# Kernel optimization log

Measured on AMD Instinct MI355X. Metric: run time of the kernel, lower is better.

The kernel has to match this reference:

```python
import math
import jax, jax.numpy as jnp
from jax import lax

D_MODEL = 1024
BATCH = 8
SEQ = 8192
DEPTH = 2
DEC_BATCH = 16
DEC_SEQ = 2048

GRID_W = 64
Q_BLOCK = 128
HEAD_DIM = 64
EPS = 1e-6

HY_WIDTH = 512
HY_ORDER = 2
SHORT_K = 3
FILT_EMB = 33
FILT_ORDER = 64
FILT_INNER = 2
HY_FAST_DECAY = 0.3
HY_SLOW_DECAY = 1.5
HY_TARGET = 1e-2
HY_SHIFT = 0.0

GQA_HEADS = 8
GQA_KV_HEADS = 2
ROPE_THETA = 10000.0

DIFF_HEADS = 4
REL_BUCKETS = 32
REL_MAX_DIST = 128

N_BRANCH = 3
COL_SIZES = (
    (HY_ORDER + 1) * HY_WIDTH,
    HY_WIDTH,
    GQA_HEADS * HEAD_DIM,
    GQA_KV_HEADS * HEAD_DIM,
    GQA_KV_HEADS * HEAD_DIM,
    GQA_HEADS * HEAD_DIM,
    DIFF_HEADS * 2 * HEAD_DIM,
    DIFF_HEADS * 2 * HEAD_DIM,
    DIFF_HEADS * 2 * HEAD_DIM,
    DIFF_HEADS * 2 * HEAD_DIM,
)
IN_COLS = sum(COL_SIZES)
GQA_WIDTH = GQA_HEADS * HEAD_DIM
DIFF_WIDTH = DIFF_HEADS * 2 * HEAD_DIM


def rms_norm(x, g):
    xf = x.astype(jnp.float32)
    y = xf * lax.rsqrt(jnp.mean(xf * xf, axis=-1, keepdims=True) + EPS)
    return (y * g.astype(jnp.float32)).astype(x.dtype)


def split_columns(u):
    parts, start = [], 0
    for size in COL_SIZES:
        parts.append(u[..., start:start + size])
        start += size
    return parts


def axial_rope_tables(L):
    rows = L // GRID_W
    row = jnp.broadcast_to(jnp.arange(rows, dtype=jnp.float32)[:, None], (rows, GRID_W)).reshape(L)
    col = jnp.broadcast_to(jnp.arange(GRID_W, dtype=jnp.float32)[None, :], (rows, GRID_W)).reshape(L)
    n_freq = HEAD_DIM // 4
    inv_freq = ROPE_THETA ** (-jnp.arange(n_freq, dtype=jnp.float32) / n_freq)
    ang = jnp.concatenate([row[:, None] * inv_freq, col[:, None] * inv_freq], axis=-1)
    return jnp.cos(ang), jnp.sin(ang)


def apply_rope(x, cos, sin):
    half = x.shape[-1] // 2
    x1, x2 = x[..., :half], x[..., half:]
    c, s = cos[None, :, None, :], sin[None, :, None, :]
    return jnp.concatenate([x1 * c - x2 * s, x2 * c + x1 * s], axis=-1).astype(x.dtype)


def t5_bucket(rel):
    nb = REL_BUCKETS // 2
    max_exact = nb // 2
    ret = (rel > 0).astype(jnp.int32) * nb
    n = jnp.abs(rel)
    nf = jnp.maximum(n, 1).astype(jnp.float32)
    large = max_exact + (jnp.log(nf / max_exact) / math.log(REL_MAX_DIST / max_exact)
                         * (nb - max_exact)).astype(jnp.int32)
    large = jnp.minimum(large, nb - 1)
    return ret + jnp.where(n < max_exact, n, large)


def hyena_positions(L):
    t01 = jnp.linspace(0.0, 1.0, L, dtype=jnp.float32)[:, None]
    bands = (FILT_EMB - 1) // 2
    w = 2.0 * math.pi * jnp.arange(L, dtype=jnp.float32)[:, None] / L
    f = jnp.linspace(1e-4, bands - 1, bands, dtype=jnp.float32)[None, :]
    z = jnp.concatenate([t01, jnp.cos(f * w), -jnp.sin(f * w)], axis=-1)
    max_decay = math.log(HY_TARGET) / HY_FAST_DECAY
    min_decay = math.log(HY_TARGET) / HY_SLOW_DECAY
    deltas = jnp.linspace(min_decay, max_decay, HY_WIDTH, dtype=jnp.float32)
    window = jnp.exp(-t01 * jnp.abs(deltas)[None, :]) + HY_SHIFT
    return z, window


def centred_short_conv(u, w, b):
    L = u.shape[1]
    pad = SHORT_K // 2
    up = jnp.pad(u, ((0, 0), (pad, pad), (0, 0)))
    out = up[:, 0:L] * w[0]
    for j in range(1, SHORT_K):
        out = out + up[:, j:j + L] * w[j]
    return out + b


def hyena_filter(z, window, w1, b1, w2, b2, wout, freq):
    a = jnp.sin(freq * (z @ w1 + b1))
    for i in range(FILT_INNER):
        a = jnp.sin(freq * (a @ w2[i] + b2[i]))
    hf = (a @ wout).reshape(-1, 2, HY_WIDTH) * window[:, None, :]
    fwd, bwd = hf[:, 0], hf[:, 1]
    return jnp.concatenate([fwd, jnp.zeros_like(fwd[:1]), bwd[:0:-1]], axis=0).astype(jnp.float32)


def bidir_fftconv(u, c):
    L = u.shape[1]
    uf = jnp.fft.rfft(u.astype(jnp.float32), n=2 * L, axis=1)
    cf = jnp.fft.rfft(c, n=2 * L, axis=0)
    y = jnp.fft.irfft(uf * cf[None], n=2 * L, axis=1)[:, :L]
    return y.astype(u.dtype)


def gqa_attention(q, k, v):
    B, L, H, D = q.shape
    G = H // GQA_KV_HEADS
    nb = L // Q_BLOCK
    qb = q.reshape(B, nb, Q_BLOCK, GQA_KV_HEADS, G, D).transpose(1, 0, 2, 3, 4, 5)
    scale = D ** -0.5

    def block(qi):
        s = jnp.einsum('bqkgd,bskd->bkgqs', qi, k).astype(jnp.float32) * scale
        p = jax.nn.softmax(s, axis=-1).astype(v.dtype)
        return jnp.einsum('bkgqs,bskd->bqkgd', p, v)

    o = lax.map(block, qb)
    return o.transpose(1, 0, 2, 3, 4, 5).reshape(B, L, H * D)


def diff_attention(q, k, v, rel_bias, lam, lam_init, subln_g):
    B, L, H, _, D = q.shape
    nb = L // Q_BLOCK
    qb = q.reshape(B, nb, Q_BLOCK, H, 2, D).transpose(1, 0, 2, 3, 4, 5)
    starts = jnp.arange(nb, dtype=jnp.int32) * Q_BLOCK
    kpos = jnp.arange(L, dtype=jnp.int32)
    scale = D ** -0.5

    def block(args):
        qi, q0 = args
        qpos = q0 + jnp.arange(Q_BLOCK, dtype=jnp.int32)
        bucket = t5_bucket(kpos[None, :] - qpos[:, None])
        bias = jnp.take(rel_bias, bucket, axis=0).transpose(2, 0, 1).astype(jnp.float32)
        s = jnp.einsum('bqhcd,bshcd->bhcqs', qi, k).astype(jnp.float32) * scale + bias[None, :, None]
        p = jax.nn.softmax(s, axis=-1)
        a = p[:, :, 0] - lam * p[:, :, 1]
        return jnp.einsum('bhqs,bshe->bqhe', a.astype(v.dtype), v)

    o = lax.map(block, (qb, starts))
    o = o.transpose(1, 0, 2, 3, 4).reshape(B, L, H, 2 * D)
    o = rms_norm(o, subln_g) * (1.0 - lam_init)
    return o.reshape(B, L, H * 2 * D)


def mixer_layer(x, l, p, rope_cos, rope_sin, z, window, rel_bias):
    B, L, _ = x.shape
    h = rms_norm(x, p['norm_g'][l])
    u = h @ p['w_in'][l]
    (hy_u, hy_gate, gq_q, gq_k, gq_v, gq_gate, df_q, df_k, df_v, df_gate) = split_columns(u)

    hy = centred_short_conv(hy_u, p['hy_conv_w'][l], p['hy_conv_b'][l])
    x0, x1, hv = hy[..., :HY_WIDTH], hy[..., HY_WIDTH:2 * HY_WIDTH], hy[..., 2 * HY_WIDTH:]
    filt = hyena_filter(z, window, p['hy_f_w1'][l], p['hy_f_b1'][l], p['hy_f_w2'][l],
                        p['hy_f_b2'][l], p['hy_f_wout'][l], p['hy_f_freq'][l])
    hv = hv * x1
    hv = bidir_fftconv(hv, filt) + hv * p['hy_bias'][l]
    y_hy = (hv * x0) * jax.nn.silu(hy_gate)

    q = gq_q.reshape(B, L, GQA_HEADS, HEAD_DIM)
    k = gq_k.reshape(B, L, GQA_KV_HEADS, HEAD_DIM)
    v = gq_v.reshape(B, L, GQA_KV_HEADS, HEAD_DIM)
    q = apply_rope(rms_norm(q, p['q_norm_g'][l]), rope_cos, rope_sin)
    k = apply_rope(rms_norm(k, p['k_norm_g'][l]), rope_cos, rope_sin)
    y_gq = gqa_attention(q, k, v) * jax.nn.silu(gq_gate)

    dq = df_q.reshape(B, L, DIFF_HEADS, 2, HEAD_DIM)
    dk = df_k.reshape(B, L, DIFF_HEADS, 2, HEAD_DIM)
    dv = df_v.reshape(B, L, DIFF_HEADS, 2 * HEAD_DIM)
    lam_init = 0.8 - 0.6 * math.exp(-0.3 * l)
    lam = (jnp.exp(jnp.sum(p['lam_q1'][l].astype(jnp.float32) * p['lam_k1'][l].astype(jnp.float32)))
           - jnp.exp(jnp.sum(p['lam_q2'][l].astype(jnp.float32) * p['lam_k2'][l].astype(jnp.float32)))
           + lam_init)
    y_df = diff_attention(dq, dk, dv, rel_bias, lam, lam_init, p['diff_subln_g'][l]) * jax.nn.silu(df_gate)

    gates = jax.nn.sigmoid((h @ p['w_merge'][l] + p['b_merge'][l]).astype(jnp.float32))
    gates = gates.reshape(B, L, N_BRANCH, D_MODEL).astype(x.dtype)
    merged = (gates[:, :, 0] * (y_hy @ p['w_branch_hy'][l])
              + gates[:, :, 1] * (y_gq @ p['w_branch_gqa'][l])
              + gates[:, :, 2] * (y_df @ p['w_branch_diff'][l]))
    return merged @ p['w_out'][l]


def encoder_trunk(x, p, rel_bias, final_g):
    L = x.shape[1]
    rope_cos, rope_sin = axial_rope_tables(L)
    z, window = hyena_positions(L)
    for l in range(DEPTH):
        x = x + mixer_layer(x, l, p, rope_cos, rope_sin, z, window, rel_bias)
    return rms_norm(x, final_g)


def setup_inputs(seed: int = 0) -> dict:
    key = jax.random.key(seed)
    ks = iter(list(jax.random.split(key, 40)))

    def nrm(shape, scale):
        return jax.random.normal(next(ks), shape, jnp.float32) * scale

    def gain(shape, base=1.0):
        return base + 0.02 * jax.random.normal(next(ks), shape, jnp.float32)

    d = {}
    d['x_prompt'] = nrm((BATCH, SEQ, D_MODEL), 1.0)
    d['x_sample'] = nrm((DEC_BATCH, DEC_SEQ, D_MODEL), 1.0)
    d['rel_bias'] = nrm((REL_BUCKETS, DIFF_HEADS), 0.5)
    d['norm_g'] = gain((DEPTH, D_MODEL))
    d['w_in'] = nrm((DEPTH, D_MODEL, IN_COLS), D_MODEL ** -0.5)
    d['hy_conv_w'] = nrm((DEPTH, SHORT_K, (HY_ORDER + 1) * HY_WIDTH), SHORT_K ** -0.5)
    d['hy_conv_b'] = nrm((DEPTH, (HY_ORDER + 1) * HY_WIDTH), 0.02)
    d['hy_f_w1'] = nrm((DEPTH, FILT_EMB, FILT_ORDER), FILT_EMB ** -0.5)
    d['hy_f_b1'] = nrm((DEPTH, FILT_ORDER), 0.1)
    d['hy_f_w2'] = nrm((DEPTH, FILT_INNER, FILT_ORDER, FILT_ORDER), FILT_ORDER ** -0.5)
    d['hy_f_b2'] = nrm((DEPTH, FILT_INNER, FILT_ORDER), 0.1)
    d['hy_f_wout'] = nrm((DEPTH, FILT_ORDER, 2 * HY_WIDTH), 0.05 * FILT_ORDER ** -0.5)
    d['hy_f_freq'] = gain((DEPTH, FILT_ORDER))
    d['hy_bias'] = nrm((DEPTH, HY_WIDTH), 1.0)
    d['q_norm_g'] = gain((DEPTH, HEAD_DIM))
    d['k_norm_g'] = gain((DEPTH, HEAD_DIM))
    d['lam_q1'] = nrm((DEPTH, HEAD_DIM), 0.1)
    d['lam_k1'] = nrm((DEPTH, HEAD_DIM), 0.1)
    d['lam_q2'] = nrm((DEPTH, HEAD_DIM), 0.1)
    d['lam_k2'] = nrm((DEPTH, HEAD_DIM), 0.1)
    d['diff_subln_g'] = gain((DEPTH, 2 * HEAD_DIM))
    d['w_branch_hy'] = nrm((DEPTH, HY_WIDTH, D_MODEL), HY_WIDTH ** -0.5)
    d['w_branch_gqa'] = nrm((DEPTH, GQA_WIDTH, D_MODEL), GQA_WIDTH ** -0.5)
    d['w_branch_diff'] = nrm((DEPTH, DIFF_WIDTH, D_MODEL), DIFF_WIDTH ** -0.5)
    d['w_merge'] = nrm((DEPTH, D_MODEL, N_BRANCH * D_MODEL), D_MODEL ** -0.5)
    d['b_merge'] = nrm((DEPTH, N_BRANCH * D_MODEL), 0.02)
    d['w_out'] = nrm((DEPTH, D_MODEL, D_MODEL), D_MODEL ** -0.5)
    d['final_g'] = gain((D_MODEL,))
    return d


def reference(x_prompt, x_sample, rel_bias, norm_g, w_in, hy_conv_w, hy_conv_b, hy_f_w1, hy_f_b1,
              hy_f_w2, hy_f_b2, hy_f_wout, hy_f_freq, hy_bias, q_norm_g, k_norm_g, lam_q1, lam_k1,
              lam_q2, lam_k2, diff_subln_g, w_branch_hy, w_branch_gqa, w_branch_diff, w_merge, b_merge,
              w_out, final_g):
    p = dict(norm_g=norm_g, w_in=w_in, hy_conv_w=hy_conv_w, hy_conv_b=hy_conv_b, hy_f_w1=hy_f_w1,
# ... rest of the reference not shown
```

## Files before the change

### kernel.hip

```cpp
#include <hip/hip_runtime.h>
#include <hip/hip_cooperative_groups.h>
#include <cstdio>
#include <cstdint>
namespace cg = cooperative_groups;
__device__ __forceinline__ int ltid() { int t = (int)threadIdx.x; asm volatile("" : "+v"(t)); return t; }
__device__ __forceinline__ float shx(float v, int o) { const int l = ltid() & 63; return __int_as_float(__builtin_amdgcn_ds_bpermute((l ^ o) << 2, __float_as_int(v))); }
__device__ __forceinline__ int lbid() { int b = (int)blockIdx.x; asm volatile("" : "+s"(b)); return b; }
namespace pg8 {
#define PG8_LAS __attribute__((address_space(3)))
typedef unsigned short bf16_t;
typedef short bf16x8 __attribute__((ext_vector_type(8)));
typedef float f32x4 __attribute__((ext_vector_type(4)));
typedef unsigned u32x4 __attribute__((ext_vector_type(4)));
constexpr int BM = 256, BK = 64, HALF = 128, HTB = HALF * BK * 2  , STAGE_BYTES = 8 * HTB, NXCD = 8, WGM = 8;

__host__ __device__ __forceinline__ int lds_byte(int r, int c) { const int st = (r >> 4) * 2 + (c >> 5), rr = r & 15, cc = c & 31, ob = rr * 64 + cc * 2; return st * 1024 + (ob ^ (((ob >> 9) & 1) << 5)); }
__host__ __device__ __forceinline__ void stage_rc(int b, int& R, int& C) { const int st = b / 1024, sb = b % 1024, swz = sb ^ (((sb >> 9) & 1) << 5); R = (st >> 1) * 16 + swz / 64; C = (st & 1) * 32 + (swz % 64) / 2; }
__host__ __device__ __forceinline__ int perm32(int rho) { const int n = rho >> 4, i = rho & 15; return 8 * (i >> 2) + 4 * n + (i & 3); }

struct Unit { int pm, pn; };
struct Gemm { const bf16_t* A; const bf16_t* Bt; int M, N, K; };

struct StaticOrder {
    int nM, nN, nwg, G, c;
// ... 301 lines not shown
__device__ __forceinline__ unsigned pk2(float lo, float hi) { return f2bf(lo) | (f2bf(hi) << 16); }
__device__ __forceinline__ float silu(float x) { return x * __builtin_amdgcn_rcpf(1.0f + __builtin_amdgcn_exp2f(-LOG2E * x)); }
__device__ __forceinline__ float wave_sum(float v) {
#pragma unroll
    for (int o = 1; o < 64; o <<= 1) v += shx(v, o);
    return v;
}
__device__ __forceinline__ double kd(double v) { asm volatile("" : "+s"(v)); return v; }
__device__ __forceinline__ void sincos_rev(double r, float& s, float& c) {
    r -= __builtin_rint(r);
    const double k = __builtin_rint(r * 4.0);
    const double x = (r - k * 0.25) * kd(6.283185307179586476925);
    const double x2 = x * x;
    double sp = kd(1.0 / 6227020800.0); sp = sp * x2 + kd(-1.0 / 39916800); sp = sp * x2 + kd(1.0 / 362880); sp = sp * x2 + kd(-1.0 / 5040); sp = sp * x2 + kd(1.0 / 120); sp = sp * x2 + kd(-1.0 / 6); sp = sp * x2 + 1.0; sp *= x;
    double cp = kd(-1.0 / 87178291200.0); cp = cp * x2 + kd(1.0 / 479001600.0); cp = cp * x2 + kd(-1.0 / 3628800); cp = cp * x2 + kd(1.0 / 40320); cp = cp * x2 + kd(-1.0 / 720); cp = cp * x2 + kd(1.0 / 24); cp = cp * x2 + (-0.5); cp = cp * x2 + 1.0;
    const int q = ((int)k) & 3;
    const float sf = (float)sp, cf = (float)cp;
    s = (q == 0) ? sf : (q == 1) ? cf : (q == 2) ? -sf : -cf;
    c = (q == 0) ? cf : (q == 1) ? -sf : (q == 2) ? -cf : sf;
}
__device__ __forceinline__ float sin_acc(float x) { float s, c; sincos_rev((double)x * 0.15915494309189533577, s, c); return s; }

__device__ __forceinline__ void transpose_item(const float* W, int K, int N, bf16* WT, int row_off, LAS float* scr, int item, int lane) {
    const int nblk = N / 32, kb = item / nblk, nb = item % nblk, k0 = 64 * kb, n0 = 32 * nb;
#pragma unroll 8
    for (int i = 0; i < 32; ++i) { const int kk = 2 * i + (lane >> 5); scr[kk * 33 + (lane & 31)] = W[(size_t)(k0 + kk) * N + n0 + (lane & 31)]; }
    asm volatile("s_waitcnt lgkmcnt(0)" ::: "memory");
    const int c = lane & 7;
#pragma unroll
    for (int j = 0; j < 4; ++j) { const int n = (lane >> 3) + 8 * j; const LAS float* s = scr + (8 * c) * 33 + n;
        u32x4 o; o.x = pk2(s[0 * 33], s[1 * 33]); o.y = pk2(s[2 * 33], s[3 * 33]); o.z = pk2(s[4 * 33], s[5 * 33]); o.w = pk2(s[6 * 33], s[7 * 33]);
        *(u32x4*)(WT + (size_t)(row_off + n0 + n) * K + k0 + 8 * c) = o; }
    asm volatile("s_waitcnt lgkmcnt(0)" ::: "memory");
}

__device__ __forceinline__ f32x2 cmul(f32x2 a, f32x2 b) { return (f32x2){a.x * b.x - a.y * b.y, a.x * b.y + a.y * b.x}; }
__device__ __forceinline__ f32x2 cmulc(f32x2 a, f32x2 b) { return (f32x2){a.x * b.x + a.y * b.y, a.y * b.x - a.x * b.y}; }
__device__ __forceinline__ f32x2 cconj(f32x2 a) { return (f32x2){a.x, -a.y}; }
template <int LOG4> __device__ __forceinline__ int digitrev(int k) { unsigned x = __builtin_bitreverse32((unsigned)k) >> (32 - 2 * LOG4); return (int)(((x & 0x55555555u) << 1) | ((x >> 1) & 0x55555555u)); }
__device__ __forceinline__ unsigned cvtpk(float lo, float hi);
#define PADI(i) ((i) + ((i) >> 4))
#define W16C 0.92387953251128674f
#define W16S 0.38268343236508977f
#define W16H 0.70710678118654752f
__device__ __forceinline__ f32x2 w16(int m) { return m == 0 ? (f32x2){1.f, 0.f} : m == 1 ? (f32x2){W16C, -W16S} : m == 2 ? (f32x2){W16H, -W16H} : m == 3 ? (f32x2){W16S, -W16C} : m == 4 ? (f32x2){0.f, -1.f} : m == 6 ? (f32x2){-W16H, -W16H} : (f32x2){-W16C, W16S}; }
__device__ __forceinline__ void bfly_fwd(f32x2& a0, f32x2& a1, f32x2& a2, f32x2& a3) {
    const f32x2 t0 = a0 + a2, t1 = a0 - a2, t2 = a1 + a3, t3 = a1 - a3;
    a0 = t0 + t2; a2 = t0 - t2; a1 = (f32x2){t1.x + t3.y, t1.y - t3.x}; a3 = (f32x2){t1.x - t3.y, t1.y + t3.x};
}
__device__ __forceinline__ void bfly_inv(f32x2& b0, f32x2& b1, f32x2& b2, f32x2& b3) {
    const f32x2 t0 = b0 + b2, t1 = b0 - b2, t2 = b1 + b3, t3 = b1 - b3;
    b0 = t0 + t2; b2 = t0 - t2; b1 = (f32x2){t1.x - t3.y, t1.y + t3.x}; b3 = (f32x2){t1.x + t3.y, t1.y - t3.x};
}
template <int LOG4, int BATCH = 1, int PS0 = 0> __device__ __forceinline__ void fft_fwd(LAS f32x2* buf, const f32x2* __restrict__ tw, int tid) {
    constexpr int N = 1 << (2 * LOG4), TWS = 16384 / N;
    constexpr int NPAD = N + N / 16, NLEV = LOG4 - 2, NP16 = NLEV / 2;
#pragma unroll 1
    for (int ps = PS0; ps < NP16; ++ps) {
        const int lq4 = 2 * (LOG4 - 2 * ps) - 2, lq16 = lq4 - 2, q4 = 1 << lq4, q16 = 1 << lq16, tsA = TWS << (4 * ps), tsB = tsA << 2;
        constexpr int TOT = BATCH * N / 16, IT = (TOT + NT - 1) / NT;
#pragma unroll
        for (int i = 0; i < IT; ++i) { const int jg = tid + i * NT; if (TOT % NT != 0 && jg >= TOT) break; const int bo = (jg >> (2 * LOG4 - 4)) * NPAD, j = jg & (N / 16 - 1);
            const int blk = j >> lq16, jj = j & (q16 - 1), base = (blk << (lq4 + 2)) + jj;
            f32x2 wa[4], wb = tw[jj * tsB];
#pragma unroll
            for (int b = 0; b < 4; ++b) wa[b] = tw[(jj + b * q16) * tsA];
            f32x2 e[4][4];
#pragma unroll
            for (int a = 0; a < 4; ++a)
#pragma unroll
                for (int b = 0; b < 4; ++b) e[a][b] = buf[bo + PADI(base + b * q16 + a * q4)];
#pragma unroll
            for (int b = 0; b < 4; ++b) { bfly_fwd(e[0][b], e[1][b], e[2][b], e[3][b]); const f32x2 w2 = cmul(wa[b], wa[b]), w3 = cmul(w2, wa[b]); e[1][b] = cmul(e[1][b], wa[b]); e[2][b] = cmul(e[2][b], w2); e[3][b] = cmul(e[3][b], w3); }
            { const f32x2 w2 = cmul(wb, wb), w3 = cmul(w2, wb);
#pragma unroll
              for (int a = 0; a < 4; ++a) { bfly_fwd(e[a][0], e[a][1], e[a][2], e[a][3]); e[a][1] = cmul(e[a][1], wb); e[a][2] = cmul(e[a][2], w2); e[a][3] = cmul(e[a][3], w3); } }
#pragma unroll
            for (int a = 0; a < 4; ++a)
#pragma unroll
                for (int b = 0; b < 4; ++b) buf[bo + PADI(base + b * q16 + a * q4)] = e[a][b];
        }
        __syncthreads();
    }
#pragma unroll 1
    for (int pass = 2 * NP16; pass < NLEV; ++pass) {
        const int lq = 2 * (LOG4 - pass) - 2, q4 = 1 << lq, n = q4 << 2, tstep = TWS << (2 * pass);
        constexpr int IT = BATCH * N / 4 / NT;
        f32x2 wl[IT];
#pragma unroll
        for (int i = 0; i < IT; ++i) wl[i] = tw[((tid + i * NT) & (q4 - 1)) * tstep];
#pragma unroll
        for (int i = 0; i < IT; ++i) { const int jg = tid + i * NT, bo = (jg >> (2 * LOG4 - 2)) * NPAD, j = jg & (N / 4 - 1);
            const int blk = j >> lq, jj = j & (q4 - 1), base = blk * n + jj;
            const int i0 = bo + PADI(base), i1 = bo + PADI(base + q4), i2 = bo + PADI(base + 2 * q4), i3 = bo + PADI(base + 3 * q4);
            const f32x2 w1 = wl[i];
            f32x2 a0 = buf[i0], a1 = buf[i1], a2 = buf[i2], a3 = buf[i3];
            bfly_fwd(a0, a1, a2, a3);
            const f32x2 w2 = cmul(w1, w1), w3 = cmul(w2, w1);
            buf[i0] = a0; buf[i1] = cmul(a1, w1); buf[i2] = cmul(a2, w2); buf[i3] = cmul(a3, w3);
        }
        __syncthreads();
    }
#pragma unroll 1
    for (int b = tid; b < BATCH * N / 16; b += NT) {
        LAS f32x2* xb = buf + 17 * b; f32x2 x[16];
#pragma unroll
        for (int e = 0; e < 16; ++e) x[e] = xb[e];
#pragma unroll
        for (int jj = 0; jj < 4; ++jj) { bfly_fwd(x[jj], x[jj + 4], x[jj + 8], x[jj + 12]); if (jj) { x[jj + 4] = cmul(x[jj + 4], w16(jj)); x[jj + 8] = cmul(x[jj + 8], w16(2 * jj)); x[jj + 12] = cmul(x[jj + 12], w16(3 * jj)); } }
#pragma unroll
        for (int q = 0; q < 4; ++q) bfly_fwd(x[4 * q], x[4 * q + 1], x[4 * q + 2], x[4 * q + 3]);
#pragma unroll
        for (int e = 0; e < 16; ++e) xb[e] = x[e];
    }
    __syncthreads();
}
template <int LOG4, int BATCH = 1, int PS0 = 0> __device__ __forceinline__ void fft_inv(LAS f32x2* buf, const f32x2* __restrict__ tw, int tid) {
    constexpr int N = 1 << (2 * LOG4), TWS = 16384 / N;
#pragma unroll 1
    for (int b = tid; b < BATCH * N / 16; b += NT) {
        LAS f32x2* xb = buf + 17 * b; f32x2 x[16];
#pragma unroll
        for (int e = 0; e < 16; ++e) x[e] = xb[e];
#pragma unroll
        for (int q = 0; q < 4; ++q) bfly_inv(x[4 * q], x[4 * q + 1], x[4 * q + 2], x[4 * q + 3]);
#pragma unroll
        for (int jj = 0; jj < 4; ++jj) { if (jj) { x[jj + 4] = cmulc(x[jj + 4], w16(jj)); x[jj + 8] = cmulc(x[jj + 8], w16(2 * jj)); x[jj + 12] = cmulc(x[jj + 12], w16(3 * jj)); } bfly_inv(x[jj], x[jj + 4], x[jj + 8], x[jj + 12]); }
#pragma unroll
        for (int e = 0; e < 16; ++e) xb[e] = x[e];
    }
    __syncthreads();
    constexpr int NPAD = N + N / 16, NLEV = LOG4 - 2, NP16 = NLEV / 2;
#pragma unroll 1
    for (int pass = NLEV - 1; pass >= 2 * NP16; --pass) {
        const int lq = 2 * (LOG4 - pass) - 2, q4 = 1 << lq, n = q4 << 2, tstep = TWS << (2 * pass);
        constexpr int IT = BATCH * N / 4 / NT;
        f32x2 wl[IT];
#pragma unroll
        for (int i = 0; i < IT; ++i) wl[i] = tw[((tid + i * NT) & (q4 - 1)) * tstep];
#pragma unroll
        for (int i = 0; i < IT; ++i) { const int jg = tid + i * NT, bo = (jg >> (2 * LOG4 - 2)) * NPAD, j = jg & (N / 4 - 1);
            const int blk = j >> lq, jj = j & (q4 - 1), base = blk * n + jj;
            const int i0 = bo + PADI(base), i1 = bo + PADI(base + q4), i2 = bo + PADI(base + 2 * q4), i3 = bo + PADI(base + 3 * q4);
            const f32x2 w1 = wl[i];
            const f32x2 w2 = cmul(w1, w1), w3 = cmul(w2, w1);
            f32x2 b0 = buf[i0], b1 = cmulc(buf[i1], w1), b2 = cmulc(buf[i2], w2), b3 = cmulc(buf[i3], w3);
            bfly_inv(b0, b1, b2, b3);
            buf[i0] = b0; buf[i1] = b1; buf[i2] = b2; buf[i3] = b3;
        }
        __syncthreads();
    }
#pragma unroll 1
    for (int ps = NP16 - 1; ps >= PS0; --ps) {
        const int lq4 = 2 * (LOG4 - 2 * ps) - 2, lq16 = lq4 - 2, q4 = 1 << lq4, q16 = 1 << lq16, tsA = TWS << (4 * ps), tsB = tsA << 2;
        constexpr int TOT = BATCH * N / 16, IT = (TOT + NT - 1) / NT;
#pragma unroll
        for (int i = 0; i < IT; ++i) { const int jg = tid + i * NT; if (TOT % NT != 0 && jg >= TOT) break; const int bo = (jg >> (2 * LOG4 - 4)) * NPAD, j = jg & (N / 16 - 1);
            const int blk = j >> lq16, jj = j & (q16 - 1), base = (blk << (lq4 + 2)) + jj;
            f32x2 wa[4], wb = tw[jj * tsB];
#pragma unroll
            for (int b = 0; b < 4; ++b) wa[b] = tw[(jj + b * q16) * tsA];
            f32x2 e[4][4];
#pragma unroll
            for (int a = 0; a < 4; ++a)
#pragma unroll
                for (int b = 0; b < 4; ++b) e[a][b] = buf[bo + PADI(base + b * q16 + a * q4)];
            { const f32x2 w2 = cmul(wb, wb), w3 = cmul(w2, wb);
#pragma unroll
              for (int a = 0; a < 4; ++a) { e[a][1] = cmulc(e[a][1], wb); e[a][2] = cmulc(e[a][2], w2); e[a][3] = cmulc(e[a][3], w3); bfly_inv(e[a][0], e[a][1], e[a][2], e[a][3]); } }
#pragma unroll
            for (int b = 0; b < 4; ++b) { const f32x2 w2 = cmul(wa[b], wa[b]), w3 = cmul(w2, wa[b]); e[1][b] = cmulc(e[1][b], wa[b]); e[2][b] = cmulc(e[2][b], w2); e[3][b] = cmulc(e[3][b], w3); bfly_inv(e[0][b], e[1][b], e[2][b], e[3][b]); }
#pragma unroll
            for (int a = 0; a < 4; ++a)
#pragma unroll
                for (int b = 0; b < 4; ++b) buf[bo + PADI(base + b * q16 + a * q4)] = e[a][b];
        }
        __syncthreads();
    }
}
template <int LOG4> __device__ __forceinline__ void fft_first_from_global(LAS f32x2* buf, const f32x2* __restrict__ tw, const f32x2* __restrict__ src, int tid) {
    constexpr int N = 1 << (2 * LOG4), TWS = 16384 / N, q4 = N / 4, q16 = N / 16, IT = N / 16 / NT;
    static_assert(N / 16 % NT == 0, "one or more items per thread");
#pragma unroll
    for (int i = 0; i < IT; ++i) { const int jj = tid + i * NT;
// ... 83 lines not shown
    __syncthreads();
}
__device__ __forceinline__ void step_pro_a(const AV& a, LAS unsigned char* lds) {
    const int tid = ltid(), lane = tid & 63, wave = tid >> 6, G = gridDim.x;
    unsigned char* ws = AWS;
    { f32x2* tw = (f32x2*)(ws + WS_TW); for (int m = lbid() * NT + tid; m < 16384; m += G * NT) { float s, c; sincos_rev((double)m / 16384.0, s, c); tw[m] = (f32x2){c, -s}; } }
    { f32x2* rt = (f32x2*)(ws + WS_ROPE);
      for (int e = lbid() * NT + tid; e < 8192 * 32; e += G * NT) { const int pos = e >> 5, i = e & 31; const int pp = (i < 16) ? (pos >> 6) : (pos & 63);
          const double inv = ROPE_IF[i & 15]; float sn, cs; sincos_rev((double)pp * inv * 0.15915494309189533577, sn, cs); rt[e] = (f32x2){cs, sn}; } }
    { const float* g = AIN(I_NORMG); bf16* HN0 = (bf16*)(ws + WS_HN0); f32x4 gv[4];
#pragma unroll
      for (int j = 0; j < 4; ++j) gv[j] = *((const f32x4*)g + lane + 64 * j);
      for (int m = lbid() * NWAVES + wave; m < NTOK; m += G * NWAVES) {
          const f32x4* xr = (const f32x4*)(xin_rows(a, m)) + lane; f32x4 v[4]; float ssum = 0.f;
#pragma unroll
          for (int j = 0; j < 4; ++j) { v[j] = xr[64 * j]; ssum += (v[j].x * v[j].x + v[j].y * v[j].y) + (v[j].z * v[j].z + v[j].w * v[j].w); }
          const float rs = 1.0f / sqrtf(wave_sum(ssum) * (1.0f / DM) + EPS);
          u32x2* o8 = (u32x2*)(HN0 + (size_t)m * DM) + lane;
#pragma unroll
          for (int j = 0; j < 4; ++j) { u32x2 w; w.x = pk2(v[j].x * rs * gv[j].x, v[j].y * rs * gv[j].y); w.y = pk2(v[j].z * rs * gv[j].z, v[j].w * rs * gv[j].w); o8[64 * j] = w; } } }
    { LAS float* scr = (LAS float*)(lds + wave * 16384);
      constexpr int I_IN = 16 * (UP / 32), I_MG = 16 * (GP / 32), I_BR = 8 * 32, I_OU = 16 * 32, PER = I_IN + I_MG + 3 * I_BR + I_OU;
      for (int it = lbid() * NWAVES + wave; it < 2 * PER; it += G * NWAVES) {
          const int l = it / PER; int r = it - l * PER;
          bf16* wcat = (bf16*)(ws + WS_WCAT + l * WCAT_BYTES); bf16* wbt = (bf16*)(ws + WS_WBT + l * WBT_BYTES); bf16* wot = (bf16*)(ws + WS_WOT + l * WOT_BYTES);
          if (r < I_IN) { transpose_item(AIN(I_WIN) + (size_t)l * 1024 * UP, 1024, UP, wcat, 0, scr, r, lane); continue; } r -= I_IN;
          if (r < I_MG) { transpose_item(AIN(I_WMERGE) + (size_t)l * 1024 * GP, 1024, GP, wcat, UP, scr, r, lane); continue; } r -= I_MG;
          if (r < I_BR) { transpose_item(AIN(I_WBHY) + (size_t)l * 512 * 1024, 512, 1024, wbt, 0, scr, r, lane); continue; } r -= I_BR;
          if (r < I_BR) { transpose_item(AIN(I_WBGQ) + (size_t)l * 512 * 1024, 512, 1024, wbt, 1024, scr, r, lane); continue; } r -= I_BR;
          if (r < I_BR) { transpose_item(AIN(I_WBDF) + (size_t)l * 512 * 1024, 512, 1024, wbt, 2048, scr, r, lane); continue; } r -= I_BR;
          transpose_item(AIN(I_WOUT) + (size_t)l * 1024 * 1024, 1024, 1024, wot, 0, scr, r, lane);
      } }
}
__device__ __forceinline__ void step_pro_a2(const AV& a, LAS unsigned char* lds) {
    const int tid = ltid(), G = gridDim.x; unsigned char* ws = AWS;
    { constexpr int GPL = LP / 8 + LS / 8;
      for (int g = lbid(); g < 2 * GPL; g += G) { const int l = g / GPL; int r = g - l * GPL;
          float* hfp = (float*)(ws + WS_U + l * (HF_P_BYTES + HF_S_BYTES));
          if (r < LP / 8) hf_group((LAS float*)lds, a, l, LP, r * 8, hfp, tid);
          else hf_group((LAS float*)lds, a, l, LS, (r - LP / 8) * 8, (float*)((unsigned char*)hfp + HF_P_BYTES), tid); } }
}
template <int LOG4> __device__ __forceinline__ void filt_unit(const AV& a, LAS unsigned char* lds, int layer, int pr, const float* hf, f32x2* Pg, f32x2* Mg) {
    constexpr int N = 1 << (2 * LOG4), L = N / 2;
    const int tid = ltid(); LAS f32x2* buf = (LAS f32x2*)lds; const int c0 = 2 * pr;
    for (int n = tid; n < N; n += NT) { f32x2 v = (f32x2){0.f, 0.f};
        if (n < L) v = *(const f32x2*)(hf + (size_t)n * 1024 + c0); else if (n > L) v = *(const f32x2*)(hf + (size_t)(N - n) * 1024 + 512 + c0);
        buf[PADI(n)] = v; }
    __syncthreads();
    fft_fwd<LOG4>(buf, (const f32x2*)(AWS + WS_TW), tid);
    const float ba = AIN(I_HYBIAS)[layer * 512 + c0], bb = AIN(I_HYBIAS)[layer * 512 + c0 + 1]; const float sc = 1.0f / (float)N;
    for (int k = tid; k <= L; k += NT) { const int q1 = digitrev<LOG4>(k), q2 = digitrev<LOG4>((N - k) & (N - 1)); const f32x2 z1 = buf[PADI(q1)], z2 = buf[PADI(q2)];
        f32x2 ca = (f32x2){0.5f * (z1.x + z2.x), 0.5f * (z1.y - z2.y)}; const float dx = z1.x - z2.x, dy = z1.y + z2.y; f32x2 cb = (f32x2){0.5f * dy, -0.5f * dx};
        ca.x += ba; cb.x += bb;
        Pg[k] = (f32x2){0.5f * sc * (ca.x + cb.x), 0.5f * sc * (ca.y + cb.y)}; Mg[k] = (f32x2){0.5f * sc * (ca.x - cb.x), 0.5f * sc * (ca.y - cb.y)}; }
    __syncthreads();
}
__device__ __forceinline__ void step_pro_b(const AV& a, LAS unsigned char* lds) {
    for (int u = lbid(); u < 1024; u += gridDim.x) { const int l = u >> 9, r = u & 511; unsigned char* sp = AWS + WS_SPEC + l * SPEC_LAYER; const float* hfp = (const float*)(AWS + WS_U + l * (HF_P_BYTES + HF_S_BYTES));
        if (r < 256) filt_unit<7>(a, lds, l, r, hfp, (f32x2*)sp + (size_t)r * SPS_P, (f32x2*)(sp + SPEC_P_BYTES) + (size_t)r * SPS_P);
        else { const int pr = r - 256; filt_unit<6>(a, lds, l, pr, (const float*)((const unsigned char*)hfp + HF_P_BYTES), (f32x2*)(sp + 2 * SPEC_P_BYTES) + (size_t)pr * SPS_S, (f32x2*)(sp + 2 * SPEC_P_BYTES + SPEC_S_BYTES) + (size_t)pr * SPS_S); } }
}
__device__ __forceinline__ void step_norm(const AV& a, int c, int layer) {
    const int tid = ltid(), lane = tid & 63, wave = tid >> 6; const Chunk ck = chunk_of(c);
    const float* X = layer == 0 ? xin_rows(a, ck.tok0) : AOUT + (size_t)ck.tok0 * DM; bf16* HN = (bf16*)(AWS + WS_HN); const float* g = AIN(I_NORMG) + layer * DM;
    f32x4 gv[4];
#pragma unroll
    for (int j = 0; j < 4; ++j) gv[j] = *((const f32x4*)g + lane + 64 * j);
    for (int m = lbid() * NWAVES + wave; m < CH; m += gridDim.x * NWAVES) {
        const f32x4* xr = (const f32x4*)(X + (size_t)m * DM) + lane; f32x4 v[4]; float s = 0.f;
#pragma unroll
        for (int j = 0; j < 4; ++j) { v[j] = xr[64 * j]; s += (v[j].x * v[j].x + v[j].y * v[j].y) + (v[j].z * v[j].z + v[j].w * v[j].w); }
        const float rs = 1.0f / sqrtf(wave_sum(s) * (1.0f / DM) + EPS);
        u32x2* o8 = (u32x2*)(HN + (size_t)m * DM) + lane;
#pragma unroll
        for (int j = 0; j < 4; ++j) { u32x2 w; w.x = pk2(v[j].x * rs * gv[j].x, v[j].y * rs * gv[j].y); w.y = pk2(v[j].z * rs * gv[j].z, v[j].w * rs * gv[j].w); o8[64 * j] = w; }
    }
}
__device__ __forceinline__ void step_final(const AV& a, int row0, int row1) {
    const int tid = ltid(), lane = tid & 63, wave = tid >> 6; const float* g = AIN(I_FINALG);
    f32x4 gv[4];
#pragma unroll
    for (int j = 0; j < 4; ++j) gv[j] = *((const f32x4*)g + lane + 64 * j);
    for (int m = row0 + lbid() * NWAVES + wave; m < row1; m += gridDim.x * NWAVES) {
        f32x4* xr = (f32x4*)(AOUT + (size_t)m * DM) + lane; f32x4 v[4]; float s = 0.f;
#pragma unroll
        for (int j = 0; j < 4; ++j) { v[j] = xr[64 * j]; s += (v[j].x * v[j].x + v[j].y * v[j].y) + (v[j].z * v[j].z + v[j].w * v[j].w); }
        const float rs = 1.0f / sqrtf(wave_sum(s) * (1.0f / DM) + EPS);
#pragma unroll
        for (int j = 0; j < 4; ++j) xr[64 * j] = v[j] * rs * gv[j];
    }
}
__device__ __forceinline__ void step_prep(const AV& a, int c, int layer) {
    const Chunk ck = chunk_of(c); bf16* U = (bf16*)(AWS + WS_U);
    for (int it = lbid() * NT + ltid(); it < CH * 10; it += gridDim.x * NT) {
        const int tok = it / 10, hd = it - tok * 10; const int pos = tok & (ck.L - 1);
        bf16* p = U + (size_t)tok * UP + (hd < 8 ? C_GQ + 64 * hd : C_GK + 64 * (hd - 8));
        const float* g = (hd < 8 ? AIN(I_QNG) : AIN(I_KNG)) + layer * 64;
        float x[64];
#pragma unroll
        for (int i = 0; i < 8; ++i) { const u32x4 w = *((const u32x4*)p + i);
            x[8 * i + 0] = bflo(w.x); x[8 * i + 1] = bfhi(w.x); x[8 * i + 2] = bflo(w.y); x[8 * i + 3] = bfhi(w.y); x[8 * i + 4] = bflo(w.z); x[8 * i + 5] = bfhi(w.z); x[8 * i + 6] = bflo(w.w); x[8 * i + 7] = bfhi(w.w); }
        float ss = 0.f;
#pragma unroll
        for (int i = 0; i < 64; ++i) ss += x[i] * x[i];
        const float rs = (1.0f / sqrtf(ss * (1.0f / 64.0f) + EPS)) * (hd < 8 ? 0.125f * LOG2E : 1.0f);
#pragma unroll
        for (int i = 0; i < 64; ++i) x[i] = x[i] * rs * g[i];
// ... 288 lines not shown
    LAS float* tb = (LAS float*)(lds + ATT_TB_DIFF);
    for (int i = tid; i < 257; i += NT) { const int rel = i - 128, n = rel < 0 ? -rel : rel; int b = rel > 0 ? 16 : 0;
        if (n < 8) b += n; else { const int v = 8 + (31 - __builtin_clz((unsigned)(n * n))) - 6; b += v < 15 ? v : 15; }
        tb[i] = relb[b * 4 + h] * LOG2E; }
    const float bl = relb[15 * 4 + h] * LOG2E, br = relb[31 * 4 + h] * LOG2E;
    float lyf = (float)layer; asm volatile("" : "+v"(lyf));
    const float li = 0.8f - 0.6f * __expf(-0.3f * lyf);
    float d1, d2; { const float q1 = AIN(I_LQ1)[layer * 64 + lane], k1 = AIN(I_LK1)[layer * 64 + lane], q2 = AIN(I_LQ2)[layer * 64 + lane], k2 = AIN(I_LK2)[layer * 64 + lane]; d1 = wave_sum(q1 * k1); d2 = wave_sum(q2 * k2); }
    const float lam = __expf(d1) - __expf(d2) + li;
    const int qw0 = qb * 256 + wave * 32, qpos = qw0 + r32; const size_t row = (size_t)(seqrow0 + qpos);
    __syncthreads();
    f32x16 o[4]; float l; float ss = 0.f;
#pragma unroll 1
    for (int c = 0; c < 2; ++c) {
#pragma unroll
        for (int db = 0; db < 4; ++db)
#pragma unroll
            for (int r = 0; r < 16; ++r) o[db][r] = 0.f;
        flash_pass<128, true, true, 2>(lds, U + row * UP + C_DQ + 128 * h + 64 * c, U + (size_t)seqrow0 * UP + C_DK + 128 * h + 64 * c, U + (size_t)seqrow0 * UP + C_DV + 128 * h, L, qpos, qw0, bl, br, o, l);
        if (c == 0) { const float inv = 1.0f / l;
#pragma unroll
            for (int db = 0; db < 4; ++db)
#pragma unroll
                for (int g = 0; g < 4; ++g) { const int d = 32 * db + 8 * g + 4 * hi; *(f32x4*)(DT + row * 512 + 128 * h + d) = (f32x4){o[db][4 * g] * inv, o[db][4 * g + 1] * inv, o[db][4 * g + 2] * inv, o[db][4 * g + 3] * inv}; }
        } else { const float inv = lam / l;
#pragma unroll
            for (int db = 0; db < 4; ++db)
#pragma unroll
                for (int g = 0; g < 4; ++g) { const int d = 32 * db + 8 * g + 4 * hi; const f32x4 o0 = *(const f32x4*)(DT + row * 512 + 128 * h + d);
#pragma unroll
                    for (int e = 0; e < 4; ++e) { const float v = o0[e] - o[db][4 * g + e] * inv; o[db][4 * g + e] = v; ss += v * v; } }
        }
    }
    ss += shx(ss, 32);
    const float rs = (1.0f / sqrtf(ss * (1.0f / 128.0f) + EPS)) * (1.0f - li);
    const float* sg = AIN(I_SUBLN) + layer * 128;
#pragma unroll
    for (int db = 0; db < 4; ++db)
#pragma unroll
        for (int g = 0; g < 4; ++g) { const int d = 32 * db + 8 * g + 4 * hi; const u32x2 gw = *(const u32x2*)(U + row * UP + C_DG + 128 * h + d); const f32x4 gn = *(const f32x4*)(sg + d);
            const float y0 = o[db][4 * g] * rs * gn.x * silu(bflo(gw.x)), y1 = o[db][4 * g + 1] * rs * gn.y * silu(bfhi(gw.x)), y2 = o[db][4 * g + 2] * rs * gn.z * silu(bflo(gw.y)), y3 = o[db][4 * g + 3] * rs * gn.w * silu(bfhi(gw.y));
            u32x2 w; w.x = cvtpk(y0, y1); w.y = cvtpk(y2, y3); *(u32x2*)(Y + row * 512 + 128 * h + d) = w; }
}
template <int LOG4, int BATCH> __device__ __forceinline__ void hyena_unit(const AV& a, LAS unsigned char* lds, int seqrow0, int pr0, int layer) {
    constexpr int N = 1 << (2 * LOG4), L = N / 2, NPAD = N + N / 16;
    const int tid = ltid(); LAS f32x2* buf = (LAS f32x2*)lds;
    bf16* Y = (bf16*)(AWS + WS_Y) + (size_t)seqrow0 * 512;
    const unsigned char* sp = AWS + WS_SPEC + layer * SPEC_LAYER;
    constexpr int SPS = (LOG4 == 7) ? SPS_P : SPS_S;
    const f32x2* Pg = ((LOG4 == 7) ? (const f32x2*)sp : (const f32x2*)(sp + 2 * SPEC_P_BYTES)) + (size_t)pr0 * SPS;
    const f32x2* Mg = ((LOG4 == 7) ? (const f32x2*)(sp + SPEC_P_BYTES) : (const f32x2*)(sp + 2 * SPEC_P_BYTES + SPEC_S_BYTES)) + (size_t)pr0 * SPS;
    const f32x2* hvp = (const f32x2*)(AWS + WS_HVP) + (size_t)pr0 * CH + seqrow0; const f32x2* pmp = (const f32x2*)(AWS + WS_PMP) + (size_t)pr0 * CH + seqrow0;
    const f32x2* tw = (const f32x2*)(AWS + WS_TW);
    if constexpr (BATCH == 1) { fft_first_from_global<LOG4>(buf, tw, hvp, tid); fft_fwd<LOG4, 1, 1>(buf, tw, tid); }
    else {
#pragma unroll
        for (int b = 0; b < BATCH; ++b)
            for (int t = tid; t < L; t += NT) { buf[b * NPAD + PADI(t)] = hvp[(size_t)b * CH + t]; buf[b * NPAD + PADI(t + L)] = (f32x2){0.f, 0.f}; }
        __syncthreads();
        fft_fwd<LOG4, BATCH>(buf, tw, tid);
    }
#pragma unroll
    for (int b = 0; b < BATCH; ++b)
        for (int k = tid; k <= L; k += NT) { const int p1 = b * NPAD + PADI(digitrev<LOG4>(k)), p2 = b * NPAD + PADI(digitrev<LOG4>((N - k) & (N - 1))); const f32x2 z1 = buf[p1], z2 = buf[p2], P = Pg[(size_t)b * SPS + k], M = Mg[(size_t)b * SPS + k];
            const f32x2 y1 = cmul(z1, P) + cmul(cconj(z2), M), y2 = cmulc(z2, P) + cmulc(cconj(z1), M);
            buf[p1] = y1; if (p2 != p1) buf[p2] = y2; }
    __syncthreads();
    if constexpr (BATCH == 1) { fft_inv<LOG4, 1, 1>(buf, tw, tid); fft_last_to_global<LOG4>(buf, tw, pmp, Y + 2 * pr0, tid); }
    else { fft_inv<LOG4, BATCH>(buf, tw, tid);
    for (int t = tid; t < L; t += NT) { unsigned w[BATCH];
#pragma unroll
        for (int b = 0; b < BATCH; ++b) { const f32x2 y = buf[b * NPAD + PADI(t)], m = pmp[(size_t)b * CH + t]; w[b] = cvtpk(y.x * m.x, y.y * m.y); }
        if (BATCH == 4) *(u32x4*)(Y + (size_t)t * 512 + 2 * pr0) = (u32x4){w[0], w[BATCH > 1 ? 1 : 0], w[BATCH > 2 ? 2 : 0], w[BATCH > 3 ? 3 : 0]};
        else *(unsigned*)(Y + (size_t)t * 512 + 2 * pr0) = w[0]; } }
    __syncthreads();
}
#define XB_TMO      128
#define XB_XCNT(j)  (256  + 64 * (j))
#define XB_XSUB(j)  (1280 + 64 * (j))
#define XB_XGEN(j)  (2304 + 64 * (j))
#define XB_TOP      3328
#define XB_TOPGEN   3392
#define XCD_BAR_WORDS 3456
#define XB_SPIN_CAP (1u << 18)

__device__ __forceinline__ unsigned xb_ld(unsigned* p)              { return __hip_atomic_load(p, __ATOMIC_RELAXED, __HIP_MEMORY_SCOPE_AGENT); }
__device__ __forceinline__ unsigned xb_add(unsigned* p, unsigned v) { return __hip_atomic_fetch_add(p, v, __ATOMIC_RELAXED, __HIP_MEMORY_SCOPE_AGENT); }
__device__ __forceinline__ unsigned xb_xcc_id() { return (unsigned)__builtin_amdgcn_s_getreg((3 << 11) | 20) & 0xFu; }
#define XB_SPIN(cond, bar) do { unsigned _sp = 0; while (cond) { __builtin_amdgcn_s_sleep(1); \
    if ((++_sp & 255u) == 0u) { if (xb_ld(&(bar)[XB_TMO])) break; if (_sp > XB_SPIN_CAP) { atomicAdd(&(bar)[XB_TMO], 1u); break; } } } } while (0)

struct XcdBarrier {
    unsigned* bar; unsigned x;
    volatile LAS unsigned* st;
};

__device__ __forceinline__ XcdBarrier xcd_barrier_post(unsigned* bar, volatile LAS unsigned* st) {
    XcdBarrier b; b.bar = bar; b.x = xb_xcc_id(); b.st = st;
    if (threadIdx.x == 0) (void)xb_add(&bar[XB_XCNT(b.x)], 1u);
    return b;
}
__device__ __forceinline__ void xcd_barrier_complete(unsigned* bar, unsigned x, unsigned& nloc, unsigned& nx) {
    const unsigned G = gridDim.x * gridDim.y * gridDim.z;
    unsigned sum, cnt, mine, sp = 0u;
    for (;;) {
        sum = 0u; cnt = 0u; mine = 0u;
#pragma unroll
        for (unsigned j = 0; j < 16; ++j) { const unsigned c = xb_ld(&bar[XB_XCNT(j)]); sum += c; cnt += (c > 0u) ? 1u : 0u; mine = (j == x) ? c : mine; }
        if (sum == G) break;
        __builtin_amdgcn_s_sleep(1);
        if ((++sp & 255u) == 0u) { if (xb_ld(&bar[XB_TMO])) break; if (sp > XB_SPIN_CAP) { atomicAdd(&bar[XB_TMO], 1u); break; } }
    }
    nloc = mine > 0u ? mine : 1u; nx = cnt > 0u ? cnt : 1u;
}

__device__ __forceinline__ void xcd_barrier(const XcdBarrier& b) {
    asm volatile("s_waitcnt vmcnt(0)" ::: "memory");
    __syncthreads();
    if (threadIdx.x == 0) {
        unsigned* bar = b.bar;
        __builtin_amdgcn_s_waitcnt(0);
        unsigned nloc = b.st[0], nx = b.st[1];
// ... 111 lines not shown
```

Before: 15.31 ms.

## Fuse FFT radix-16 tails with spectral pair multiply in registers

The last radix-16 stage of the forward FFT, the conjugate-pair spectral multiply, and the first radix-16 stage of the inverse FFT now run together in registers. Each thread loads two mirrored 16-point blocks, applies both transforms and the multiply, then stores once. The P/M spectra are written in a block-permuted slot order so the fused kernel reads them contiguously. This removes two LDS round trips and two barriers per Hyena unit, at the cost of higher register pressure and intricate index mapping.

Result: no change. 15.30 ms (-0.1%).

```diff
diff --git a/kernel.hip b/kernel.hip
--- a/kernel.hip
+++ b/kernel.hip
@@ -377,7 +377,65 @@
     const f32x2 t0 = b0 + b2, t1 = b0 - b2, t2 = b1 + b3, t3 = b1 - b3;
     b0 = t0 + t2; b2 = t0 - t2; b1 = (f32x2){t1.x - t3.y, t1.y + t3.x}; b3 = (f32x2){t1.x + t3.y, t1.y - t3.x};
 }
-template <int LOG4, int BATCH = 1, int PS0 = 0> __device__ __forceinline__ void fft_fwd(LAS f32x2* buf, const f32x2* __restrict__ tw, int tid) {
+__device__ __forceinline__ void tail_fwd(f32x2 (&x)[16]) {
+#pragma unroll
+    for (int jj = 0; jj < 4; ++jj) { bfly_fwd(x[jj], x[jj + 4], x[jj + 8], x[jj + 12]); if (jj) { x[jj + 4] = cmul(x[jj + 4], w16(jj)); x[jj + 8] = cmul(x[jj + 8], w16(2 * jj)); x[jj + 12] = cmul(x[jj + 12], w16(3 * jj)); } }
+#pragma unroll
+    for (int q = 0; q < 4; ++q) bfly_fwd(x[4 * q], x[4 * q + 1], x[4 * q + 2], x[4 * q + 3]);
+}
+__device__ __forceinline__ void tail_inv(f32x2 (&x)[16]) {
+#pragma unroll
+    for (int q = 0; q < 4; ++q) bfly_inv(x[4 * q], x[4 * q + 1], x[4 * q + 2], x[4 * q + 3]);
+#pragma unroll
+    for (int jj = 0; jj < 4; ++jj) { if (jj) { x[jj + 4] = cmulc(x[jj + 4], w16(jj)); x[jj + 8] = cmulc(x[jj + 8], w16(2 * jj)); x[jj + 12] = cmulc(x[jj + 12], w16(3 * jj)); } bfly_inv(x[jj], x[jj + 4], x[jj + 8], x[jj + 12]); }
+}
+__device__ __forceinline__ void pair_mul(f32x2& z1, f32x2& z2, f32x2 P, f32x2 M) { const f32x2 a = z1, b = z2; z1 = cmul(a, P) + cmul(cconj(b), M); z2 = cmulc(b, P) + cmulc(cconj(a), M); }
+template <int LOG4, int BATCH> __device__ __forceinline__ void fft_tail_mul_tail(LAS f32x2* buf, const f32x2* __restrict__ Pg, const f32x2* __restrict__ Mg, int sps, int tid) {
+    constexpr int N = 1 << (2 * LOG4), NB = N / 16, NI = NB / 2, NPAD = N + N / 16, TOT = BATCH * NI, IT = (TOT + NT - 1) / NT;
+#define RR(e_) ((((e_) & 3) << 2) | ((e_) >> 2))
+#pragma unroll 1
+    for (int i = 0; i < IT; ++i) { const int ig = tid + i * NT; if (TOT % NT != 0 && ig >= TOT) break;
+        const int bt = ig / NI, u = ig - bt * NI; if (u == 0) continue;
+        const f32x2* P = Pg + (size_t)bt * sps; const f32x2* M = Mg + (size_t)bt * sps;
+        const int bA = ((u >> 1) << 2) | (u & 1), bB = digitrev<LOG4 - 2>(NB - digitrev<LOG4 - 2>(bA));
+        LAS f32x2* xa = buf + bt * NPAD + 17 * bA; LAS f32x2* xb = buf + bt * NPAD + 17 * bB;
+        f32x2 x[16], y[16];
+#pragma unroll
+        for (int e = 0; e < 16; ++e) { x[e] = xa[e]; y[e] = xb[e]; }
+        tail_fwd(x); tail_fwd(y);
+#pragma unroll
+        for (int e = 0; e < 16; ++e) if ((e & 3) < 2) { const int Re = RR(e), ep = RR(15 - Re);
+            pair_mul(x[e], y[ep], P[bA * 8 + Re], M[bA * 8 + Re]);
+            pair_mul(y[e], x[ep], P[bB * 8 + Re], M[bB * 8 + Re]);
+            if ((e & 7) == 5) __builtin_amdgcn_sched_barrier(0); }
+        tail_inv(x); tail_inv(y);
+#pragma unroll
+        for (int e = 0; e < 16; ++e) { xa[e] = x[e]; xb[e] = y[e]; }
+    }
+    if (tid < 2 * BATCH) {
+        const int bt = tid >> 1, sel = tid & 1; const f32x2* P = Pg + (size_t)bt * sps; const f32x2* M = Mg + (size_t)bt * sps;
+        LAS f32x2* xa = buf + bt * NPAD + 17 * digitrev<LOG4 - 2>(sel ? NB / 2 : 0);
+        f32x2 x[16];
+#pragma unroll
+        for (int e = 0; e < 16; ++e) x[e] = xa[e];
+        tail_fwd(x);
+        if (sel == 0) {
+            { f32x2 t = x[0]; pair_mul(x[0], t, P[0], M[0]); }
+            { f32x2 t = x[2]; pair_mul(x[2], t, P[N / 2], M[N / 2]); }
+#pragma unroll
+            for (int e = 1; e < 16; ++e) if ((e & 3) < 2) { const int Re = RR(e), ep = RR(16 - Re); pair_mul(x[e], x[ep], P[Re], M[Re]); }
+        } else {
+#pragma unroll
+            for (int e = 0; e < 16; ++e) if ((e & 3) < 2) { const int Re = RR(e), ep = RR(15 - Re); const int sl = digitrev<LOG4 - 2>(NB / 2) * 8 + Re; pair_mul(x[e], x[ep], P[sl], M[sl]); }
+        }
+        tail_inv(x);
+#pragma unroll
+        for (int e = 0; e < 16; ++e) xa[e] = x[e];
+    }
+#undef RR
+    __syncthreads();
+}
+template <int LOG4, int BATCH = 1, int PS0 = 0, bool TAIL = true> __device__ __forceinline__ void fft_fwd(LAS f32x2* buf, const f32x2* __restrict__ tw, int tid) {
     constexpr int N = 1 << (2 * LOG4), TWS = 16384 / N;
     constexpr int NPAD = N + N / 16, NLEV = LOG4 - 2, NP16 = NLEV / 2;
 #pragma unroll 1
@@ -426,35 +484,31 @@
         }
         __syncthreads();
     }
+    if constexpr (TAIL) {
 #pragma unroll 1
     for (int b = tid; b < BATCH * N / 16; b += NT) {
         LAS f32x2* xb = buf + 17 * b; f32x2 x[16];
 #pragma unroll
         for (int e = 0; e < 16; ++e) x[e] = xb[e];
-#pragma unroll
-        for (int jj = 0; jj < 4; ++jj) { bfly_fwd(x[jj], x[jj + 4], x[jj + 8], x[jj + 12]); if (jj) { x[jj + 4] = cmul(x[jj + 4], w16(jj)); x[jj + 8] = cmul(x[jj + 8], w16(2 * jj)); x[jj + 12] = cmul(x[jj + 12], w16(3 * jj)); } }
-#pragma unroll
-        for (int q = 0; q < 4; ++q) bfly_fwd(x[4 * q], x[4 * q + 1], x[4 * q + 2], x[4 * q + 3]);
+        tail_fwd(x);
 #pragma unroll
         for (int e = 0; e < 16; ++e) xb[e] = x[e];
     }
-    __syncthreads();
-}
-template <int LOG4, int BATCH = 1, int PS0 = 0> __device__ __forceinline__ void fft_inv(LAS f32x2* buf, const f32x2* __restrict__ tw, int tid) {
+    __syncthreads(); }
+}
+template <int LOG4, int BATCH = 1, int PS0 = 0, bool TAIL = true> __device__ __forceinline__ void fft_inv(LAS f32x2* buf, const f32x2* __restrict__ tw, int tid) {
     constexpr int N = 1 << (2 * LOG4), TWS = 16384 / N;
+    if constexpr (TAIL) {
 #pragma unroll 1
     for (int b = tid; b < BATCH * N / 16; b += NT) {
         LAS f32x2* xb = buf + 17 * b; f32x2 x[16];
 #pragma unroll
         for (int e = 0; e < 16; ++e) x[e] = xb[e];
-#pragma unroll
-        for (int q = 0; q < 4; ++q) bfly_inv(x[4 * q], x[4 * q + 1], x[4 * q + 2], x[4 * q + 3]);
-#pragma unroll
-        for (int jj = 0; jj < 4; ++jj) { if (jj) { x[jj + 4] = cmulc(x[jj + 4], w16(jj)); x[jj + 8] = cmulc(x[jj + 8], w16(2 * jj)); x[jj + 12] = cmulc(x[jj + 12], w16(3 * jj)); } bfly_inv(x[jj], x[jj + 4], x[jj + 8], x[jj + 12]); }
+        tail_inv(x);
 #pragma unroll
         for (int e = 0; e < 16; ++e) xb[e] = x[e];
     }
-    __syncthreads();
+    __syncthreads(); }
     constexpr int NPAD = N + N / 16, NLEV = LOG4 - 2, NP16 = NLEV / 2;
 #pragma unroll 1
     for (int pass = NLEV - 1; pass >= 2 * NP16; --pass) {
@@ -644,7 +698,8 @@
     for (int k = tid; k <= L; k += NT) { const int q1 = digitrev<LOG4>(k), q2 = digitrev<LOG4>((N - k) & (N - 1)); const f32x2 z1 = buf[PADI(q1)], z2 = buf[PADI(q2)];
         f32x2 ca = (f32x2){0.5f * (z1.x + z2.x), 0.5f * (z1.y - z2.y)}; const float dx = z1.x - z2.x, dy = z1.y + z2.y; f32x2 cb = (f32x2){0.5f * dy, -0.5f * dx};
         ca.x += ba; cb.x += bb;
-        Pg[k] = (f32x2){0.5f * sc * (ca.x + cb.x), 0.5f * sc * (ca.y + cb.y)}; Mg[k] = (f32x2){0.5f * sc * (ca.x - cb.x), 0.5f * sc * (ca.y - cb.y)}; }
+        const int slot = (k == L) ? L : digitrev<LOG4 - 2>(k & (N / 16 - 1)) * 8 + (k >> (2 * LOG4 - 4));
+        Pg[slot] = (f32x2){0.5f * sc * (ca.x + cb.x), 0.5f * sc * (ca.y + cb.y)}; Mg[slot] = (f32x2){0.5f * sc * (ca.x - cb.x), 0.5f * sc * (ca.y - cb.y)}; }
     __syncthreads();
 }
 __device__ __forceinline__ void step_pro_b(const AV& a, LAS unsigned char* lds) {
@@ -1039,22 +1094,17 @@
     const f32x2* Mg = ((LOG4 == 7) ? (const f32x2*)(sp + SPEC_P_BYTES) : (const f32x2*)(sp + 2 * SPEC_P_BYTES + SPEC_S_BYTES)) + (size_t)pr0 * SPS;
     const f32x2* hvp = (const f32x2*)(AWS + WS_HVP) + (size_t)pr0 * CH + seqrow0; const f32x2* pmp = (const f32x2*)(AWS + WS_PMP) + (size_t)pr0 * CH + seqrow0;
     const f32x2* tw = (const f32x2*)(AWS + WS_TW);
-    if constexpr (BATCH == 1) { fft_first_from_global<LOG4>(buf, tw, hvp, tid); fft_fwd<LOG4, 1, 1>(buf, tw, tid); }
+    if constexpr (BATCH == 1) { fft_first_from_global<LOG4>(buf, tw, hvp, tid); fft_fwd<LOG4, 1, 1, false>(buf, tw, tid); }
     else {
 #pragma unroll
         for (int b = 0; b < BATCH; ++b)
             for (int t = tid; t < L; t += NT) { buf[b * NPAD + PADI(t)] = hvp[(size_t)b * CH + t]; buf[b * NPAD + PADI(t + L)] = (f32x2){0.f, 0.f}; }
         __syncthreads();
-        fft_fwd<LOG4, BATCH>(buf, tw, tid);
-    }
-#pragma unroll
-    for (int b = 0; b < BATCH; ++b)
-        for (int k = tid; k <= L; k += NT) { const int p1 = b * NPAD + PADI(digitrev<LOG4>(k)), p2 = b * NPAD + PADI(digitrev<LOG4>((N - k) & (N - 1))); const f32x2 z1 = buf[p1], z2 = buf[p2], P = Pg[(size_t)b * SPS + k], M = Mg[(size_t)b * SPS + k];
-            const f32x2 y1 = cmul(z1, P) + cmul(cconj(z2), M), y2 = cmulc(z2, P) + cmulc(cconj(z1), M);
-            buf[p1] = y1; if (p2 != p1) buf[p2] = y2; }
-    __syncthreads();
-    if constexpr (BATCH == 1) { fft_inv<LOG4, 1, 1>(buf, tw, tid); fft_last_to_global<LOG4>(buf, tw, pmp, Y + 2 * pr0, tid); }
-    else { fft_inv<LOG4, BATCH>(buf, tw, tid);
+        fft_fwd<LOG4, BATCH, 0, false>(buf, tw, tid);
+    }
+    fft_tail_mul_tail<LOG4, BATCH>(buf, Pg, Mg, SPS, ltid());
+    if constexpr (BATCH == 1) { fft_inv<LOG4, 1, 1, false>(buf, tw, ltid()); fft_last_to_global<LOG4>(buf, tw, pmp, Y + 2 * pr0, ltid()); }
+    else { fft_inv<LOG4, BATCH, 0, false>(buf, tw, ltid());
     for (int t = tid; t < L; t += NT) { unsigned w[BATCH];
 #pragma unroll
         for (int b = 0; b < BATCH; ++b) { const f32x2 y = buf[b * NPAD + PADI(t)], m = pmp[(size_t)b * CH + t]; w[b] = cvtpk(y.x * m.x, y.y * m.y); }
```
